# Kernel tuning notes

Measured on AMD Instinct MI355X. Metric: run time of the kernel, lower is better.

Reference implementation:

```python
"""Hybrid decoder block: one residual layer of a trunk whose token mixers run in parallel on a shared RMS-normalised input and are merged by per-channel sigmoid gates (Griffin-style), followed by a PEER product-key expert channel mixer.

Inputs:  x (BATCH, SEQ, D_MODEL) residual stream, mem (BATCH, MEM_LEN, D_MODEL) memory tokens, plus per-layer parameters stacked on a leading DEPTH axis.
Output:  (BATCH, SEQ, D_MODEL).

Mixer branches (all fed by ONE combined input projection of the normalised input):
  A  stick-breaking attention (8 heads x 64): no softmax, no positions, strictly causal.
  B  dilated sliding-window attention (12 heads x 64 in 3 groups of 4 with (window, dilation) = (128,1),(512,4),(2048,16)),
     keys gathered by stride, QK-norm + ALiBi, groups merged per position by their softmax denominators -> 4 heads x 64.
  C  memory cross-attention (4 heads x 128) into MEM_LEN memory tokens, QK-norm, no positional term.
Each branch -> own D_MODEL-wide projection, gated by sigmoid(h W_gate + b), summed, then one output projection.
"""
import jax, jax.numpy as jnp
from jax import lax

D_MODEL = 1024
BATCH = 8
SEQ = 2048
DEPTH = 1

MEM_LEN = 256
HEAD_DIM = 64
Q_BLOCK = 128
EPS = 1e-6
SB_HEADS = 8
SB_WIDTH = SB_HEADS * HEAD_DIM
DIL_CONFIG = ((128, 1), (512, 4), (2048, 16))
N_DIL_GROUPS = 3
DIL_HEADS_PER_GROUP = 4
DIL_HEADS = N_DIL_GROUPS * DIL_HEADS_PER_GROUP
DIL_WIDTH = DIL_HEADS * HEAD_DIM
DIL_OUT_WIDTH = DIL_HEADS_PER_GROUP * HEAD_DIM
DIL_STREAM_KEYS = 128
ALIBI_MAX_BIAS = 8.0
MEM_HEADS = 4
MEM_HEAD_DIM = 128
MEM_WIDTH = MEM_HEADS * MEM_HEAD_DIM
N_BRANCHES = 3
IN_WIDTH = 3 * SB_WIDTH + 3 * DIL_WIDTH + MEM_WIDTH
IN_SPLITS = (SB_WIDTH, 2 * SB_WIDTH, 3 * SB_WIDTH,
             3 * SB_WIDTH + DIL_WIDTH, 3 * SB_WIDTH + 2 * DIL_WIDTH, 3 * SB_WIDTH + 3 * DIL_WIDTH)
PEER_HEADS = 8
PEER_KEYS = 128
PEER_EXPERTS = PEER_KEYS * PEER_KEYS
PEER_TOPK = 16
PEER_QDIM = 256
PEER_HALF = PEER_QDIM // 2
PEER_CHUNK = 128


def rms_norm(x, g):
    xf = x.astype(jnp.float32)
    y = xf * lax.rsqrt(jnp.mean(xf * xf, axis=-1, keepdims=True) + EPS)
    return (y * g.astype(jnp.float32)).astype(x.dtype)


def alibi_slopes(n):
    return jnp.exp2(-ALIBI_MAX_BIAS * jnp.arange(1, n + 1, dtype=jnp.float32) / n)


def stick_breaking_attention(q, k, v):
    B, H, S, dh = q.shape
    nb = S // Q_BLOCK
    q_blocks = q.reshape(B, H, nb, Q_BLOCK, dh).transpose(2, 0, 1, 3, 4)
    kpos = jnp.arange(S)
    scale = dh ** -0.5

    def block(args):
        q_blk, n = args
        z = jnp.einsum('bhqd,bhkd->bhqk', q_blk, k).astype(jnp.float32) * scale
        qpos = n * Q_BLOCK + jnp.arange(Q_BLOCK)
        past = kpos[None, :] < qpos[:, None]
        log_keep = jnp.where(past, jax.nn.log_sigmoid(-z), 0.0)
        between = lax.cumsum(log_keep, axis=3, reverse=True) - log_keep
        a = jnp.where(past, jnp.exp(jax.nn.log_sigmoid(z) + between), 0.0)
        return jnp.einsum('bhqk,bhkd->bhqd', a.astype(v.dtype), v)

    o = lax.map(block, (q_blocks, jnp.arange(nb)))
    return o.transpose(1, 2, 0, 3, 4).reshape(B, H, S, dh)


def dilated_group_attention(q, k, v, dilation, slopes):
    B, S, H, dh = q.shape
    L = S // dilation
    nb = -(-L // Q_BLOCK)
    Lp = nb * Q_BLOCK

    def to_streams(t):
        t = t.reshape(B, L, dilation, H, dh).transpose(0, 2, 3, 1, 4)
        t = jnp.pad(t, ((0, 0), (0, 0), (0, 0), (0, Lp - L), (0, 0)))
        return t.reshape(B, dilation, H, nb, Q_BLOCK, dh)

    qs, ks, vs = to_streams(q), to_streams(k), to_streams(v)

    def with_prev(t):
        prev = jnp.pad(t, ((0, 0), (0, 0), (0, 0), (1, 0), (0, 0), (0, 0)))[:, :, :, :nb]
        return jnp.concatenate([prev, t], axis=4)

    kc, vc = with_prev(ks), with_prev(vs)
    qi = jnp.arange(Q_BLOCK)
    kj = jnp.arange(2 * Q_BLOCK) - Q_BLOCK
    gap = qi[:, None] - kj[None, :]
    blk = jnp.arange(nb)
    valid = ((gap >= 0) & (gap <= DIL_STREAM_KEYS))[None] & \
            ((blk[:, None, None] * Q_BLOCK + kj[None, None, :]) >= 0)
    s = jnp.einsum('brhnqd,brhnkd->brhnqk', qs, kc).astype(jnp.float32) * dh ** -0.5
    s = s - slopes[:, None, None, None] * (gap * dilation).astype(jnp.float32)
    s = jnp.where(valid, s, -1e30)
    lse = jax.nn.logsumexp(s, axis=-1)
    p = jnp.exp(s - lse[..., None])
    o = jnp.einsum('brhnqk,brhnkd->brhnqd', p.astype(v.dtype), vc)
    o = o.reshape(B, dilation, H, Lp, dh)[:, :, :, :L].transpose(0, 3, 1, 2, 4).reshape(B, S, H, dh)
    lse = lse.reshape(B, dilation, H, Lp)[..., :L].transpose(0, 3, 1, 2).reshape(B, S, H)
    return o, lse


def dilated_mixture(q, k, v, g_q, g_k):
    q = rms_norm(q, g_q)
    k = rms_norm(k, g_k)
    slopes = alibi_slopes(DIL_HEADS)
    outs, lses = [], []
    for g, (window, dilation) in enumerate(DIL_CONFIG):
        hs = slice(g * DIL_HEADS_PER_GROUP, (g + 1) * DIL_HEADS_PER_GROUP)
        o, lse = dilated_group_attention(q[:, :, hs], k[:, :, hs], v[:, :, hs], dilation, slopes[hs])
        outs.append(o)
        lses.append(lse)
    w = jax.nn.softmax(jnp.stack(lses, axis=2), axis=2)
    o = jnp.stack(outs, axis=2)
    return jnp.sum(w[..., None].astype(o.dtype) * o, axis=2)


def memory_attention(q, mem_h, w_kv, g_q, g_k):
    B, M, _ = mem_h.shape
    kv = (mem_h @ w_kv).reshape(B, M, 2, MEM_HEADS, MEM_HEAD_DIM)
    k = rms_norm(kv[:, :, 0], g_k)
    v = kv[:, :, 1]
    q = rms_norm(q, g_q)
    s = jnp.einsum('bshd,bmhd->bhsm', q, k).astype(jnp.float32) * MEM_HEAD_DIM ** -0.5
    p = jax.nn.softmax(s, axis=-1)
    return jnp.einsum('bhsm,bmhd->bshd', p.astype(v.dtype), v)


def peer_ffn(h, w_q, subkeys, u, v):
    B, S, D = h.shape
    T = B * S
    hf = h.reshape(T, D)
    q = (hf @ w_q).reshape(T, PEER_HEADS, 2, PEER_HALF)
    sc = jnp.einsum('thpd,hpkd->thpk', q, subkeys).astype(jnp.float32)
    s1, i1 = lax.top_k(sc[:, :, 0], PEER_TOPK)
    s2, i2 = lax.top_k(sc[:, :, 1], PEER_TOPK)
    cand = (s1[..., :, None] + s2[..., None, :]).reshape(T, PEER_HEADS, PEER_TOPK * PEER_TOPK)
    cand_idx = (i1[..., :, None] * PEER_KEYS + i2[..., None, :]).reshape(T, PEER_HEADS, PEER_TOPK * PEER_TOPK)
    top_s, pos = lax.top_k(cand, PEER_TOPK)
    idx = jnp.take_along_axis(cand_idx, pos, axis=-1)
    gate = jax.nn.softmax(top_s, axis=-1)
    nc = T // PEER_CHUNK

    def chunk(args):
        hc, ic, gc = args
        act = jax.nn.gelu(jnp.einsum('chkd,cd->chk', u[ic], hc).astype(jnp.float32), approximate=False)
        w = (gc * act).astype(h.dtype)
        return jnp.einsum('chk,chkd->cd', w, v[ic])

    out = lax.map(chunk, (hf.reshape(nc, PEER_CHUNK, D),
                          idx.reshape(nc, PEER_CHUNK, PEER_HEADS, PEER_TOPK),
                          gate.reshape(nc, PEER_CHUNK, PEER_HEADS, PEER_TOPK)))
    return out.reshape(B, S, D)


def setup_inputs(seed: int = 0) -> dict:
    key = jax.random.key(seed)
    ks = jax.random.split(key, 24)
    D = D_MODEL

    def nrm(k, shape, scale):
        return jax.random.normal(k, shape, jnp.float32) * scale

    def gain(k, n):
        return 1.0 + 0.02 * jax.random.normal(k, (DEPTH, n), jnp.float32)

    return {
        'x': nrm(ks[0], (BATCH, SEQ, D), 1.0),
        'mem': nrm(ks[1], (BATCH, MEM_LEN, D), 1.0),
        'g_mix': gain(ks[2], D),
        'g_mem': gain(ks[3], D),
        'w_in': nrm(ks[4], (DEPTH, D, IN_WIDTH), D ** -0.5),
        'w_mem_kv': nrm(ks[5], (DEPTH, D, 2 * MEM_WIDTH), D ** -0.5),
        'g_q_dil': gain(ks[6], HEAD_DIM),
        'g_k_dil': gain(ks[7], HEAD_DIM),
        'g_q_mem': gain(ks[8], MEM_HEAD_DIM),
        'g_k_mem': gain(ks[9], MEM_HEAD_DIM),
        'w_o_sb': nrm(ks[10], (DEPTH, SB_WIDTH, D), SB_WIDTH ** -0.5),
        'w_o_dil': nrm(ks[11], (DEPTH, DIL_OUT_WIDTH, D), DIL_OUT_WIDTH ** -0.5),
        'w_o_mem': nrm(ks[12], (DEPTH, MEM_WIDTH, D), MEM_WIDTH ** -0.5),
        'w_gate': nrm(ks[13], (DEPTH, D, N_BRANCHES * D), D ** -0.5),
        'b_gate': nrm(ks[14], (DEPTH, N_BRANCHES * D), 0.02),
        'w_out': nrm(ks[15], (DEPTH, D, D), D ** -0.5),
        'g_ffn': gain(ks[16], D),
        'w_peer_q': nrm(ks[17], (DEPTH, D, PEER_HEADS * PEER_QDIM), D ** -0.5),
        'peer_subkeys': nrm(ks[18], (DEPTH, PEER_HEADS, 2, PEER_KEYS, PEER_HALF), PEER_HALF ** -0.5),
        'peer_u': nrm(ks[19], (DEPTH, PEER_EXPERTS, D), D ** -0.5),
        'peer_v': nrm(ks[20], (DEPTH, PEER_EXPERTS, D), (PEER_HEADS * PEER_TOPK) ** -0.5),
    }


def reference(x, mem, g_mix, g_mem, w_in, w_mem_kv, g_q_dil, g_k_dil, g_q_mem, g_k_mem,
              w_o_sb, w_o_dil, w_o_mem, w_gate, b_gate, w_out, g_ffn, w_peer_q,
              peer_subkeys, peer_u, peer_v):
    B, S, D = x.shape
    for l in range(DEPTH):
        h = rms_norm(x, g_mix[l])
        proj = h @ w_in[l]
        sb_q, sb_k, sb_v, d_q, d_k, d_v, m_q = jnp.split(proj, IN_SPLITS, axis=-1)

        def sb_heads(t):
            return t.reshape(B, S, SB_HEADS, HEAD_DIM).transpose(0, 2, 1, 3)

        y_sb = stick_breaking_attention(sb_heads(sb_q), sb_heads(sb_k), sb_heads(sb_v))
        y_sb = y_sb.transpose(0, 2, 1, 3).reshape(B, S, SB_WIDTH) @ w_o_sb[l]

        def dil_heads(t):
            return t.reshape(B, S, DIL_HEADS, HEAD_DIM)

        y_dil = dilated_mixture(dil_heads(d_q), dil_heads(d_k), dil_heads(d_v), g_q_dil[l], g_k_dil[l])
        y_dil = y_dil.reshape(B, S, DIL_OUT_WIDTH) @ w_o_dil[l]

        mem_h = rms_norm(mem, g_mem[l])
        y_mem = memory_attention(m_q.reshape(B, S, MEM_HEADS, MEM_HEAD_DIM), mem_h, w_mem_kv[l],
                                 g_q_mem[l], g_k_mem[l])
        y_mem = y_mem.reshape(B, S, MEM_WIDTH) @ w_o_mem[l]

        gates = jax.nn.sigmoid(h @ w_gate[l] + b_gate[l]).reshape(B, S, N_BRANCHES, D)
        merged = gates[:, :, 0] * y_sb + gates[:, :, 1] * y_dil + gates[:, :, 2] * y_mem
        x = x + merged @ w_out[l]

        h2 = rms_norm(x, g_ffn[l])
        x = x + peer_ffn(h2, w_peer_q[l], peer_subkeys[l], peer_u[l], peer_v[l])
    return x
```

## Files before the change

kernel.hip:

```cpp
#include <hip/hip_runtime.h>
#include <hip/hip_cooperative_groups.h>
#include <stdint.h>
#include <cstdio>
namespace cg = cooperative_groups;

#ifndef PROBE_DUP
#define PROBE_DUP 0
#endif
#ifndef MK_FUSED
#define MK_FUSED 1
#endif

typedef unsigned short u16;
typedef __attribute__((ext_vector_type(8))) short bf16x8;
typedef __attribute__((ext_vector_type(16))) float f32x16;
typedef __attribute__((ext_vector_type(2))) float f32x2;
typedef __attribute__((ext_vector_type(2))) __bf16 bf16x2_t;

#define DI __device__ __forceinline__
#define NTHR 512
#define WPB 8

constexpr int T_ = 16384;
constexpr size_t MB = 1048576;
// ... 295 lines not shown
    }
    int token = tok0 + row, b = token / SL, t = token % SL;
    int pp = (t % r) * Lr + t / r;
    u16* dst = base + ((size_t)(b * H + head0 + hl) * SL + pp) * HD + d0;
    *reinterpret_cast<uint4*>(dst) = pack8(v);
  }
}
template <int HD, bool BLOCKED>
DI void epi_transposed(const float* Cs, u16* base, int H, int head0, int r, int SL, int tok0, int tid) {
  const int b = tok0 / SL, t0 = tok0 % SL, Lr = SL / r;
#pragma unroll 2
  for (int pass = 0; pass < 8; ++pass) {
    int u = tid + 512 * pass, col = u & 127, cj = u >> 7, c = cj % r, j = cj / r;
    float v[8];
#pragma unroll
    for (int e = 0; e < 8; ++e) v[e] = Cs[(c + r * (8 * j + e)) * CLD + col];
    int hl = col / HD, d = col % HD;
    int pp = c * Lr + t0 / r + 8 * j;
    u16* dst = BLOCKED ? base + ((size_t)(b * H + head0 + hl) * (SL >> 5) + (pp >> 5)) * (HD * 32) + d * 32 + (pp & 31)
                       : base + ((size_t)(b * H + head0 + hl) * HD + d) * SL + pp;
    *reinterpret_cast<uint4*>(dst) = pack8(v);
  }
}

DI void transpose_tile(const float* src, int N, u16* dst, int dst_ld, int tk, int tn, float* tile) {
  const int tid = threadIdx.x;
#pragma unroll
  for (int i = 0; i < 2; ++i) {
    int r = (tid >> 4) + 32 * i, c4 = (tid & 15) * 4;
    float4 v = *reinterpret_cast<const float4*>(src + (size_t)(tk * 64 + r) * N + tn * 64 + c4);
    tile[r * 65 + c4] = v.x; tile[r * 65 + c4 + 1] = v.y; tile[r * 65 + c4 + 2] = v.z; tile[r * 65 + c4 + 3] = v.w;
  }
  __syncthreads();
  {
    int nn = (tid >> 3), kc = (tid & 7) * 8;
    float v[8];
#pragma unroll
    for (int j = 0; j < 8; ++j) v[j] = tile[(kc + j) * 65 + nn];
    *reinterpret_cast<uint4*>(dst + (size_t)(tn * 64 + nn) * dst_ld + tk * 64 + kc) = pack8(v);
  }
  __syncthreads();
}
DI void rmsnorm_row(const float* src, const float* gain, u16* dst) {
  const int lane = threadIdx.x & 63;
  float4 v[4];
  float ss = 0.f;
#pragma unroll
  for (int i = 0; i < 4; ++i) {
    v[i] = *reinterpret_cast<const float4*>(src + i * 256 + lane * 4);
    ss += v[i].x * v[i].x + v[i].y * v[i].y + v[i].z * v[i].z + v[i].w * v[i].w;
  }
  ss = wave_sum(ss);
  float rstd = rsqrtf(ss * (1.f / 1024.f) + 1e-6f);
#pragma unroll
  for (int i = 0; i < 4; ++i) {
    float4 g = *reinterpret_cast<const float4*>(gain + i * 256 + lane * 4);
    uint2 o; o.x = pack2(v[i].x * rstd * g.x, v[i].y * rstd * g.y); o.y = pack2(v[i].z * rstd * g.z, v[i].w * rstd * g.w);
    *reinterpret_cast<uint2*>(dst + i * 256 + lane * 4) = o;
  }
}
DI void fp8_row(const float* src, unsigned char* dst, float* inv_scale) {
  const int lane = threadIdx.x & 63;
  float4 v[4];
  float am = 0.f;
#pragma unroll
  for (int i = 0; i < 4; ++i) {
    v[i] = *reinterpret_cast<const float4*>(src + lane * 16 + i * 4);
    am = fmaxf(am, fmaxf(fmaxf(fabsf(v[i].x), fabsf(v[i].y)), fmaxf(fabsf(v[i].z), fabsf(v[i].w))));
  }
#pragma unroll
  for (int o = 32; o; o >>= 1) am = fmaxf(am, __shfl_xor(am, o));
  float e = (am > 0.f) ? floorf(log2f(256.f / am)) : 0.f;
  e = fminf(fmaxf(e, -100.f), 100.f);
  const float sc = exp2f(e);
  uint4 o;
  unsigned* ow = reinterpret_cast<unsigned*>(&o);
#pragma unroll
  for (int i = 0; i < 4; ++i) {
    int w = __builtin_amdgcn_cvt_pk_fp8_f32(v[i].x * sc, v[i].y * sc, 0, false);
    w = __builtin_amdgcn_cvt_pk_fp8_f32(v[i].z * sc, v[i].w * sc, w, true);
    ow[i] = (unsigned)w;
  }
  *reinterpret_cast<uint4*>(dst + lane * 16) = o;
  if (lane == 0) *inv_scale = exp2f(-e);
}
DI void rmsnorm_row2(const float* s0, const float* g0, u16* d0, const float* s1, const float* g1, u16* d1) {
  const int lane = threadIdx.x & 63;
  float4 a[4], b[4];
#pragma unroll
  for (int i = 0; i < 4; ++i) { a[i] = *reinterpret_cast<const float4*>(s0 + i * 256 + lane * 4); b[i] = *reinterpret_cast<const float4*>(s1 + i * 256 + lane * 4); }
  float sa = 0.f, sb = 0.f;
#pragma unroll
  for (int i = 0; i < 4; ++i) {
    sa += a[i].x * a[i].x + a[i].y * a[i].y + a[i].z * a[i].z + a[i].w * a[i].w;
    sb += b[i].x * b[i].x + b[i].y * b[i].y + b[i].z * b[i].z + b[i].w * b[i].w;
  }
#pragma unroll
  for (int o = 32; o; o >>= 1) { sa += __shfl_xor(sa, o); sb += __shfl_xor(sb, o); }
  const float ra = rsqrtf(sa * (1.f / 1024.f) + 1e-6f), rb = rsqrtf(sb * (1.f / 1024.f) + 1e-6f);
#pragma unroll
  for (int i = 0; i < 4; ++i) {
    float4 ga = *reinterpret_cast<const float4*>(g0 + i * 256 + lane * 4);
    float4 gb = *reinterpret_cast<const float4*>(g1 + i * 256 + lane * 4);
    uint2 o; o.x = pack2(a[i].x * ra * ga.x, a[i].y * ra * ga.y); o.y = pack2(a[i].z * ra * ga.z, a[i].w * ra * ga.w);
    *reinterpret_cast<uint2*>(d0 + i * 256 + lane * 4) = o;
    o.x = pack2(b[i].x * rb * gb.x, b[i].y * rb * gb.y); o.y = pack2(b[i].z * rb * gb.z, b[i].w * rb * gb.w);
    *reinterpret_cast<uint2*>(d1 + i * 256 + lane * 4) = o;
  }
}
DI void fp8_row2(const float* s0, unsigned char* d0, float* i0, const float* s1, unsigned char* d1, float* i1) {
  const int lane = threadIdx.x & 63;
  float4 a[4], b[4];
#pragma unroll
  for (int i = 0; i < 4; ++i) { a[i] = *reinterpret_cast<const float4*>(s0 + lane * 16 + i * 4); b[i] = *reinterpret_cast<const float4*>(s1 + lane * 16 + i * 4); }
  float ma = 0.f, mb = 0.f;
#pragma unroll
  for (int i = 0; i < 4; ++i) {
    ma = fmaxf(ma, fmaxf(fmaxf(fabsf(a[i].x), fabsf(a[i].y)), fmaxf(fabsf(a[i].z), fabsf(a[i].w))));
    mb = fmaxf(mb, fmaxf(fmaxf(fabsf(b[i].x), fabsf(b[i].y)), fmaxf(fabsf(b[i].z), fabsf(b[i].w))));
  }
#pragma unroll
  for (int o = 32; o; o >>= 1) { ma = fmaxf(ma, __shfl_xor(ma, o)); mb = fmaxf(mb, __shfl_xor(mb, o)); }
  float ea = (ma > 0.f) ? floorf(log2f(256.f / ma)) : 0.f, eb = (mb > 0.f) ? floorf(log2f(256.f / mb)) : 0.f;
  ea = fminf(fmaxf(ea, -100.f), 100.f); eb = fminf(fmaxf(eb, -100.f), 100.f);
  const float sca = exp2f(ea), scb = exp2f(eb);
  uint4 oa, ob;
  unsigned* wa = reinterpret_cast<unsigned*>(&oa); unsigned* wb = reinterpret_cast<unsigned*>(&ob);
#pragma unroll
  for (int i = 0; i < 4; ++i) {
    int w = __builtin_amdgcn_cvt_pk_fp8_f32(a[i].x * sca, a[i].y * sca, 0, false);
    w = __builtin_amdgcn_cvt_pk_fp8_f32(a[i].z * sca, a[i].w * sca, w, true);
    wa[i] = (unsigned)w;
    w = __builtin_amdgcn_cvt_pk_fp8_f32(b[i].x * scb, b[i].y * scb, 0, false);
    w = __builtin_amdgcn_cvt_pk_fp8_f32(b[i].z * scb, b[i].w * scb, w, true);
    wb[i] = (unsigned)w;
  }
  *reinterpret_cast<uint4*>(d0 + (size_t)(lane >> 3) * (16384 * 128) + (lane & 7) * 16) = oa;
  *reinterpret_cast<uint4*>(d1 + (size_t)(lane >> 3) * (16384 * 128) + (lane & 7) * 16) = ob;
  if (lane == 0) { *i0 = exp2f(-ea); *i1 = exp2f(-eb); }
}
DI void convert_range(const float* src, u16* dst, size_t n8, size_t start, size_t stride) {
  for (size_t i = start; i < n8; i += stride) {
    float4 a = *reinterpret_cast<const float4*>(src + i * 8);
    float4 b = *reinterpret_cast<const float4*>(src + i * 8 + 4);
    uint4 o; o.x = pack2(a.x, a.y); o.y = pack2(a.z, a.w); o.z = pack2(b.x, b.y); o.w = pack2(b.z, b.w);
    *reinterpret_cast<uint4*>(dst + i * 8) = o;
  }
}

__device__ void phase0(const Params& p, int bid, int nb, char* smem) {
  float* tile = reinterpret_cast<float*>(smem);
  char* ws = p.ws;
  const int NTT = 1088 + 768 + 256 + 128 + 64 + 128 + 256 + 512;
  for (int it = bid; it < NTT; it += nb) {
    int i = it;
    const float* src; int N; u16* dst; int ld;
    if (i < 1088) { src = p.w_in; N = 4352; dst = (u16*)(ws + OFF_WINT); ld = 1024; }
    else if ((i -= 1088) < 768) { src = p.w_gate; N = 3072; dst = (u16*)(ws + OFF_WGT); ld = 1024; }
    else if ((i -= 768) < 256) { src = p.w_mem_kv; N = 1024; dst = (u16*)(ws + OFF_WKVT); ld = 1024; }
    else if ((i -= 256) < 128) { src = p.w_o_sb; N = 1024; dst = (u16*)(ws + OFF_WOT); ld = 1280; }
    else if ((i -= 128) < 64) { src = p.w_o_dil; N = 1024; dst = (u16*)(ws + OFF_WOT) + 512; ld = 1280; }
    else if ((i -= 64) < 128) { src = p.w_o_mem; N = 1024; dst = (u16*)(ws + OFF_WOT) + 768; ld = 1280; }
    else if ((i -= 128) < 256) { src = p.w_out; N = 1024; dst = (u16*)(ws + OFF_WOUTT); ld = 1024; }
    else { i -= 256; src = p.w_peer_q; N = 2048; dst = (u16*)(ws + OFF_WPQT); ld = 1024; }
    int ntn = N / 64;
    transpose_tile(src, N, dst, ld, i / ntn, i % ntn, tile);
  }
  const int w = __builtin_amdgcn_readfirstlane(threadIdx.x >> 6);
  u16* hbf = (u16*)((char*)p.out + OUT_OFF_H);
  u16* memh = (u16*)((char*)p.out + OUT_OFF_MEMH);
  {
    const int stride = nb * WPB;
    for (int row = bid * WPB + w; row < T_ + 2048; row += 2 * stride) {
      const int r1 = row + stride;
      const float* s0 = (row < T_) ? p.x + (size_t)row * 1024 : p.mem + (size_t)(row - T_) * 1024;
      const float* g0 = (row < T_) ? p.g_mix : p.g_mem;
      u16* d0 = (row < T_) ? hbf + (size_t)row * 1024 : memh + (size_t)(row - T_) * 1024;
      if (r1 < T_ + 2048) {
        const float* s1 = (r1 < T_) ? p.x + (size_t)r1 * 1024 : p.mem + (size_t)(r1 - T_) * 1024;
        const float* g1 = (r1 < T_) ? p.g_mix : p.g_mem;
        u16* d1 = (r1 < T_) ? hbf + (size_t)r1 * 1024 : memh + (size_t)(r1 - T_) * 1024;
        rmsnorm_row2(s0, g0, d0, s1, g1, d1);
      } else rmsnorm_row(s0, g0, d0);
    }
  }
  convert_range(p.subkeys, (u16*)(ws + OFF_SUBK), 262144 / 8, (size_t)bid * NTHR + threadIdx.x, (size_t)nb * NTHR);
  float* usc = (float*)(ws + OFF_USC);
  if (nb * 70 < 16384)
  for (int row = bid * WPB + w; row < 16384; row += nb * WPB)
    fp8_row2(p.peer_u + (size_t)row * 1024, (unsigned char*)(ws + OFF_U8) + (size_t)row * 128, usc + row * 2,
             p.peer_v + (size_t)row * 1024, (unsigned char*)(ws + OFF_V8) + (size_t)row * 128, usc + row * 2 + 1);
}

DI void p1_epilogue(const Params& p, char* ws, const float* Cs, int c0, int tok0, int kv, int tid) {
  if (!kv) {
    if (c0 < 512) epi_rowmajor<64, false>(Cs, (u16*)(ws + OFF_QSB), 8, c0 / 64, nullptr, 0.125f, 1, 2048, tok0, tid);
    else if (c0 < 1024) epi_rowmajor<64, false>(Cs, (u16*)(ws + OFF_KSB), 8, (c0 - 512) / 64, nullptr, 1.f, 1, 2048, tok0, tid);
    else if (c0 < 1536) epi_transposed<64, true>(Cs, (u16*)(ws + OFF_VTSB), 8, (c0 - 1024) / 64, 1, 2048, tok0, tid);
    else if (c0 < 2304) { int h0 = (c0 - 1536) / 64; epi_rowmajor<64, true>(Cs, (u16*)(ws + OFF_QD), 12, h0, p.g_q_dil, 0.125f, 1 << (2 * (h0 >> 2)), 2048, tok0, tid); }
    else if (c0 < 3072) { int h0 = (c0 - 2304) / 64; epi_rowmajor<64, true>(Cs, (u16*)(ws + OFF_KD), 12, h0, p.g_k_dil, 1.f, 1 << (2 * (h0 >> 2)), 2048, tok0, tid); }
    else if (c0 < 3840) { int h0 = (c0 - 3072) / 64; epi_transposed<64, true>(Cs, (u16*)(ws + OFF_VTD), 12, h0, 1 << (2 * (h0 >> 2)), 2048, tok0, tid); }
    else epi_rowmajor<128, true>(Cs, (u16*)(ws + OFF_QM), 4, (c0 - 3840) / 128, p.g_q_mem, 0.08838834764831845f, 1, 2048, tok0, tid);
  } else {
    if (c0 < 512) epi_rowmajor<128, true>(Cs, (u16*)(ws + OFF_KM), 4, c0 / 128, p.g_k_mem, 1.f, 1, 256, tok0, tid);
    else epi_transposed<128, false>(Cs, (u16*)(ws + OFF_VTM), 4, (c0 - 512) / 128, 1, 256, tok0, tid);
  }
}
__device__ void phase1(const Params& p, int bid, int nb, char* smem) {
  char* ws = p.ws;
  float* Cs = reinterpret_cast<float*>(smem);
  const u16* hbf = (const u16*)((char*)p.out + OUT_OFF_H);
  const u16* memh = (const u16*)((char*)p.out + OUT_OFF_MEMH);
  const int xcd = bid & 7, lb = bid >> 3, nlb = (nb + 7 - xcd) >> 3;
  for (int li = lb; li < 128; li += nlb) {
    const int tid = launder(threadIdx.x);
    f32x16 acc[4][2];
    zero_acc8(acc);
    const int tm = li >> 1, tn = 2 * xcd + (li & 1);
    gemm_mainloop8(acc, LdPlain{hbf + (size_t)tm * 256 * 1024, 1024}, LdPlain{(const u16*)(ws + OFF_WINT) + (size_t)tn * 256 * 1024, 1024}, 1024, smem, tid);
#pragma unroll 1
    for (int bj = 0; bj < 2; ++bj) {
      stage_half(acc, Cs, tid, bj);
      __syncthreads();
      p1_epilogue(p, ws, Cs, tn * 256 + bj * 128, tm * 256, 0, tid);
      __syncthreads();
    }
  }
  for (int hi = lb; hi < 24; hi += nlb) {
    const int tid = launder(threadIdx.x);
    f32x16 acc[2][2];
#pragma unroll
    for (int a = 0; a < 2; ++a)
#pragma unroll
      for (int b = 0; b < 2; ++b) acc[a][b] = zero16();
    int kv, tm, c0;
    if (hi < 16) { kv = 0; tm = 8 * xcd + (hi >> 1); c0 = 16 * 256 + (hi & 1) * 128; }
    else { kv = 1; tm = xcd; c0 = (hi - 16) * 128; }
    if (!kv) gemm_mainloop(acc, LdPlain{hbf + (size_t)tm * 256 * 1024, 1024}, LdPlain{(const u16*)(ws + OFF_WINT) + (size_t)c0 * 1024, 1024}, 1024, smem, tid);
    else gemm_mainloop(acc, LdPlain{memh + (size_t)tm * 256 * 1024, 1024}, LdPlain{(const u16*)(ws + OFF_WKVT) + (size_t)c0 * 1024, 1024}, 1024, smem, tid);
    stage_acc(acc, Cs, tid);
    __syncthreads();
    p1_epilogue(p, ws, Cs, c0, tm * 256, kv, tid);
    __syncthreads();
  }
}

DI void pack_p(const float* a, bf16x8& p0, bf16x8& p1) {
  uint4 u0 = pack8(a), u1 = pack8(a + 8);
  p0 = as_bf16x8(u0); p1 = as_bf16x8(u1);
}
DI void write_ot(const f32x16& o, float scale, u16* rowp, int db, int h) {
#pragma unroll
  for (int g = 0; g < 4; ++g) {
    uint2 v; v.x = pack2(o[4 * g] * scale, o[4 * g + 1] * scale); v.y = pack2(o[4 * g + 2] * scale, o[4 * g + 3] * scale);
    *reinterpret_cast<uint2*>(rowp + 32 * db + 8 * g + 4 * h) = v;
  }
}

#define KV_DECL uint4 sk0, sk1, sk2, sk3, sv0, sv1, sv2, sv3;
#define KV_FETCH(Kb, Vb, key0) { \
    const char* kp_ = reinterpret_cast<const char*>(Kb) + (uint32_t)((key0) * 128 + lane * 16); \
    const char* vp_ = reinterpret_cast<const char*>(Vb) + (uint32_t)(((key0) >> 5) * 4096 + lane * 16); \
    sk0 = *reinterpret_cast<const uint4*>(kp_); sk1 = *reinterpret_cast<const uint4*>(kp_ + 1024); \
    sk2 = *reinterpret_cast<const uint4*>(kp_ + 2048); sk3 = *reinterpret_cast<const uint4*>(kp_ + 3072); \
    sv0 = *reinterpret_cast<const uint4*>(vp_); sv1 = *reinterpret_cast<const uint4*>(vp_ + 1024); \
    sv2 = *reinterpret_cast<const uint4*>(vp_ + 2048); sv3 = *reinterpret_cast<const uint4*>(vp_ + 3072); }
#define KV_PARK(lk) { \
    char* lv_ = (lk) + 4096; const int kr_ = lane >> 3, kc_ = lane & 7, vd_ = lane >> 2, vq_ = lane & 3; \
    *reinterpret_cast<uint4*>((lk) + swz(kr_, kc_)) = sk0; *reinterpret_cast<uint4*>((lk) + swz(kr_ + 8, kc_)) = sk1; \
    *reinterpret_cast<uint4*>((lk) + swz(kr_ + 16, kc_)) = sk2; *reinterpret_cast<uint4*>((lk) + swz(kr_ + 24, kc_)) = sk3; \
    *reinterpret_cast<uint4*>(lv_ + vd_ * 64 + ((vq_ ^ ((vd_ >> 2) & 3)) << 4)) = sv0; \
    *reinterpret_cast<uint4*>(lv_ + (vd_ + 16) * 64 + ((vq_ ^ (((vd_ + 16) >> 2) & 3)) << 4)) = sv1; \
    *reinterpret_cast<uint4*>(lv_ + (vd_ + 32) * 64 + ((vq_ ^ (((vd_ + 32) >> 2) & 3)) << 4)) = sv2; \
    *reinterpret_cast<uint4*>(lv_ + (vd_ + 48) * 64 + ((vq_ ^ (((vd_ + 48) >> 2) & 3)) << 4)) = sv3; }
DI void kv_frags(bf16x8 (&kf)[4], bf16x8 (&vf)[2][2], const char* lk, int pin, int n, int h) {
  const char* lv = lk + 4096;
#pragma unroll
  for (int ks = 0; ks < 4; ++ks) kf[ks] = *reinterpret_cast<const bf16x8*>(lk + swz(pin, 4 * h + ks));
#pragma unroll
  for (int db = 0; db < 2; ++db)
#pragma unroll
    for (int s = 0; s < 2; ++s) {
      const int d = 32 * db + n;
      vf[db][s] = *reinterpret_cast<const bf16x8*>(lv + d * 64 + (((2 * s + h) ^ ((d >> 2) & 3)) << 4));
    }
}

__device__ void sb_task(const char* ws, char* outb, char* lk, int b, int hd, int qt) {
  const int lane = threadIdx.x & 63, n = lane & 31, h = lane >> 5;
  const u16* Qb = (const u16*)(ws + OFF_QSB) + (size_t)(b * 8 + hd) * 2048 * 64;
  const u16* Kb = (const u16*)(ws + OFF_KSB) + (size_t)(b * 8 + hd) * 2048 * 64;
  const u16* Vb = (const u16*)(ws + OFF_VTSB) + (size_t)(b * 8 + hd) * 64 * 2048;
  const int q0 = qt * 32;
  bf16x8 qf[4];
#pragma unroll
  for (int ks = 0; ks < 4; ++ks) qf[ks] = ld16(Qb + (uint32_t)((q0 + n) * 64 + 32 * h + 8 * ks));
  f32x16 o0 = zero16(), o1 = zero16();
  float carry = 0.f;
  const int pin = pi32(n);
  KV_DECL
  KV_FETCH(Kb, Vb, q0)
  for (int kb = qt; kb >= 0; --kb) {
    KV_PARK(lk)
    KV_FETCH(Kb, Vb, (kb > 0 ? kb - 1 : 0) * 32)
    bf16x8 kf[4], vf[2][2];
    kv_frags(kf, vf, lk, pin, n, h);
    f32x16 z = zero16();
// ... 560 lines not shown
    HX[0] = f32x2{bf_lo(pxa.x), bf_hi(pxa.x)}; HX[1] = f32x2{bf_lo(pxa.y), bf_hi(pxa.y)}; HX[2] = f32x2{bf_lo(pxa.z), bf_hi(pxa.z)}; HX[3] = f32x2{bf_lo(pxa.w), bf_hi(pxa.w)}; \
    HX[4] = f32x2{bf_lo(pxb.x), bf_hi(pxb.x)}; HX[5] = f32x2{bf_lo(pxb.y), bf_hi(pxb.y)}; HX[6] = f32x2{bf_lo(pxb.z), bf_hi(pxb.z)}; HX[7] = f32x2{bf_lo(pxb.w), bf_hi(pxb.w)}; \
    if ((tt) + nwv < T_) P7B_PREFETCH((tt) + nwv) \
    __builtin_amdgcn_fence(__ATOMIC_RELEASE, "wavefront"); __builtin_amdgcn_wave_barrier(); \
    _Pragma("unroll") for (int it = 0; it < 16; ++it) { const int e_ = LB[it * 8 + j]; BUF[it] = *reinterpret_cast<const uint4*>(U8 + (uint32_t)(e_ * 128 + c * 16)); } }
#define P7B_COMP(BUF, HX, tt) { \
    float d_[16]; \
    _Pragma("unroll") for (int it = 0; it < 16; ++it) { \
      f32x2 d2 = cvt8(BUF[it].x, false) * HX[0]; \
      d2 += cvt8(BUF[it].x, true) * HX[1]; d2 += cvt8(BUF[it].y, false) * HX[2]; d2 += cvt8(BUF[it].y, true) * HX[3]; \
      d2 += cvt8(BUF[it].z, false) * HX[4]; d2 += cvt8(BUF[it].z, true) * HX[5]; d2 += cvt8(BUF[it].w, false) * HX[6]; d2 += cvt8(BUF[it].w, true) * HX[7]; \
      d_[it] = d2.x + d2.y; } \
    float e_[8]; \
    _Pragma("unroll") for (int i = 0; i < 8; ++i) { float mine = c2 ? d_[i + 8] : d_[i], snd = c2 ? d_[i] : d_[i + 8]; e_[i] = mine + DPP_F(snd, 0x141); } \
    float f_[4]; \
    _Pragma("unroll") for (int i = 0; i < 4; ++i) { float mine = c1 ? e_[i + 4] : e_[i], snd = c1 ? e_[i] : e_[i + 4]; f_[i] = mine + DPP_F(snd, 0x4E); } \
    float g_[2]; \
    _Pragma("unroll") for (int i = 0; i < 2; ++i) { float mine = c0 ? f_[i + 2] : f_[i], snd = c0 ? f_[i] : f_[i + 2]; g_[i] = mine + DPP_F(snd, 0xB1); } \
    PD[(size_t)(tt) * 128 + itb * 8 + j] = g_[0]; PD[(size_t)(tt) * 128 + (itb + 1) * 8 + j] = g_[1]; }
  int t = lwv;
  uint4 bA[16], bB[16];
  f32x2 hA[8], hB[8];
  if (t < T_) { P7B_PREFETCH(t) P7B_STAGE(lidx0, bA, hA, t) }
  for (; t < T_; t += 2 * nwv) {
    const int t1 = t + nwv, t2 = t + 2 * nwv;
    if (t1 < T_) P7B_STAGE(lidx1, bB, hB, t1)
    P7B_COMP(bA, hA, t)
    if (t1 < T_) {
      if (t2 < T_) P7B_STAGE(lidx0, bA, hA, t2)
      P7B_COMP(bB, hB, t1)
    }
  }
}

__device__ void phase7b2(const Params& p, int bid, int nb) {
  char* ws = p.ws;
  const int lane = threadIdx.x & 63, w = __builtin_amdgcn_readfirstlane(threadIdx.x >> 6);
  const float* USC = (const float*)(ws + OFF_USC);
  const float* rowss = (const float*)(ws + OFF_ROWSS);
  const int* LIDX = (const int*)(ws + OFF_LIDX);
  const float* GATE = (const float*)(ws + OFF_GATE);
  const float* PD = (const float*)(ws + OFF_PD);
  float* WF = (float*)(ws + OFF_WFIN);
  for (int t = bid * WPB + w; t < T_; t += nb * WPB) {
    const int e0 = LIDX[(size_t)t * 128 + lane], e1 = LIDX[(size_t)t * 128 + 64 + lane];
    const float g0 = GATE[(size_t)t * 128 + lane], g1 = GATE[(size_t)t * 128 + 64 + lane];
    float d0 = 0.f, d1 = 0.f;
#pragma unroll
    for (int x = 0; x < 8; ++x) { d0 += PD[((size_t)x * T_ + t) * 128 + lane]; d1 += PD[((size_t)x * T_ + t) * 128 + 64 + lane]; }
    const float pss = (lane < 8) ? rowss[(size_t)t * 8 + lane] : 0.f;
    const float rstd = rsqrtf(wave_sum(pss) * (1.f / 1024.f) + 1e-6f);
    const float2 sc0 = *reinterpret_cast<const float2*>(USC + (size_t)e0 * 2);
    const float2 sc1 = *reinterpret_cast<const float2*>(USC + (size_t)e1 * 2);
    const float da = d0 * rstd * sc0.x, db = d1 * rstd * sc1.x;
    const float acta = 0.5f * da * (1.f + erff(da * 0.70710678118654752f));
    const float actb = 0.5f * db * (1.f + erff(db * 0.70710678118654752f));
    float sa = g0, sb = g1;
    DPP_ADDF(sa, 0xB1); DPP_ADDF(sa, 0x4E); DPP_ADDF(sa, 0x141); DPP_ADDF(sa, 0x140);
    DPP_ADDF(sb, 0xB1); DPP_ADDF(sb, 0x4E); DPP_ADDF(sb, 0x141); DPP_ADDF(sb, 0x140);
    WF[(size_t)t * 128 + lane] = (g0 / sa) * acta * sc0.y;
    WF[(size_t)t * 128 + 64 + lane] = (g1 / sb) * actb * sc1.y;
  }
}

__device__ void phase7c(const Params& p, int bid, int nb, char* smem, float* dstbase) {
  char* ws = p.ws;
  const int lane = threadIdx.x & 63, w = __builtin_amdgcn_readfirstlane(threadIdx.x >> 6);
  int* lidx0 = reinterpret_cast<int*>(smem) + w * 1536;
  int* lidx1 = lidx0 + 128;
  float* lw0 = reinterpret_cast<float*>(smem) + w * 1536 + 256;
  float* lw1 = lw0 + 128;
  float* red = reinterpret_cast<float*>(smem) + w * 1536 + 512;
  const int* LIDX = (const int*)(ws + OFF_LIDX);
  const float* WF = (const float*)(ws + OFF_WFIN);
  const int xs = bid & 7;
  const unsigned char* V8 = (const unsigned char*)(ws + OFF_V8) + (size_t)xs * (16384 * 128);
  const int lwv = (bid >> 3) * WPB + w, nwv = ((nb + 7 - xs) >> 3) * WPB;
  const int j = lane >> 3, c = lane & 7;
  const uint32_t coff = (uint32_t)(xs * 128 + c * 16);
  int pe0 = 0, pe1 = 0; float pw0 = 0.f, pw1 = 0.f;
#define P7C_PREFETCH(tt) { pe0 = LIDX[(size_t)(tt) * 128 + lane]; pe1 = LIDX[(size_t)(tt) * 128 + 64 + lane]; \
    pw0 = WF[(size_t)(tt) * 128 + lane]; pw1 = WF[(size_t)(tt) * 128 + 64 + lane]; }
#define P7C_STAGE(LB, LWB, BUF, tt) { \
    LB[lane] = pe0; LB[lane + 64] = pe1; LWB[lane] = pw0; LWB[lane + 64] = pw1; \
    if ((tt) + nwv < T_) P7C_PREFETCH((tt) + nwv) \
    __builtin_amdgcn_fence(__ATOMIC_RELEASE, "wavefront"); __builtin_amdgcn_wave_barrier(); \
    _Pragma("unroll") for (int it = 0; it < 16; ++it) { const int e_ = LB[it * 8 + j]; BUF[it] = *reinterpret_cast<const uint4*>(V8 + (uint32_t)(e_ * 128 + c * 16)); } }
#define P7C_COMP(LWB, BUF, tt) { \
    f32x2 acc[8]; \
    _Pragma("unroll") for (int q = 0; q < 8; ++q) acc[q] = f32x2{0.f, 0.f}; \
    _Pragma("unroll") for (int it = 0; it < 16; ++it) { \
      const float wk_ = LWB[it * 8 + j]; const f32x2 w2 = f32x2{wk_, wk_}; \
      acc[0] += w2 * cvt8(BUF[it].x, false); acc[1] += w2 * cvt8(BUF[it].x, true); \
      acc[2] += w2 * cvt8(BUF[it].y, false); acc[3] += w2 * cvt8(BUF[it].y, true); \
      acc[4] += w2 * cvt8(BUF[it].z, false); acc[5] += w2 * cvt8(BUF[it].z, true); \
      acc[6] += w2 * cvt8(BUF[it].w, false); acc[7] += w2 * cvt8(BUF[it].w, true); } \
    _Pragma("unroll") for (int q = 0; q < 4; ++q) \
      *reinterpret_cast<float4*>(red + j * 128 + c * 16 + q * 4) = make_float4(acc[2 * q].x, acc[2 * q].y, acc[2 * q + 1].x, acc[2 * q + 1].y); \
    __builtin_amdgcn_fence(__ATOMIC_RELEASE, "wavefront"); __builtin_amdgcn_wave_barrier(); \
    float2 sum = *reinterpret_cast<const float2*>(red + 2 * lane); \
    _Pragma("unroll") for (int jj = 1; jj < 8; ++jj) { float2 v = *reinterpret_cast<const float2*>(red + jj * 128 + 2 * lane); sum.x += v.x; sum.y += v.y; } \
    const size_t o = (size_t)(tt) * 1024 + xs * 128 + 2 * lane; \
    float2 x0 = *reinterpret_cast<const float2*>(p.out + o); \
    x0.x += sum.x; x0.y += sum.y; \
    *reinterpret_cast<float2*>(dstbase + o) = x0; \
    __builtin_amdgcn_fence(__ATOMIC_RELEASE, "wavefront"); __builtin_amdgcn_wave_barrier(); }
  int t = lwv;
  uint4 bA[16], bB[16];
  if (t < T_) { P7C_PREFETCH(t) P7C_STAGE(lidx0, lw0, bA, t) }
  for (; t < T_; t += 2 * nwv) {
    const int t1 = t + nwv, t2 = t + 2 * nwv;
    if (t1 < T_) P7C_STAGE(lidx1, lw1, bB, t1)
    P7C_COMP(lw0, bA, t)
    if (t1 < T_) {
      if (t2 < T_) P7C_STAGE(lidx0, lw0, bA, t2)
      P7C_COMP(lw1, bB, t1)
    }
  }
}

#define XB_TMO      128
#define XB_XCNT(j)  (256  + 64 * (j))
#define XB_XSUB(j)  (1280 + 64 * (j))
#define XB_XGEN(j)  (2304 + 64 * (j))
#define XB_TOP      3328
#define XB_TOPGEN   3392
#define XCD_BAR_WORDS 3456
#define XB_SPIN_CAP (1u << 20)
#define LAS __attribute__((address_space(3)))
DI unsigned xb_ld(unsigned* p)              { return __hip_atomic_load(p, __ATOMIC_RELAXED, __HIP_MEMORY_SCOPE_AGENT); }
DI unsigned xb_add(unsigned* p, unsigned v) { return __hip_atomic_fetch_add(p, v, __ATOMIC_RELAXED, __HIP_MEMORY_SCOPE_AGENT); }
DI unsigned xb_xcc_id() { return (unsigned)__builtin_amdgcn_s_getreg((3 << 11) | 20) & 0xFu; }
#define XB_SPIN(cond, bar) do { unsigned _sp = 0; while (cond) { __builtin_amdgcn_s_sleep(1); \
    if ((++_sp & 255u) == 0u) { if (xb_ld(&(bar)[XB_TMO])) break; if (_sp > XB_SPIN_CAP) { atomicAdd(&(bar)[XB_TMO], 1u); break; } } } } while (0)
struct XcdBarrier { unsigned* bar; unsigned x; volatile LAS unsigned* st; };
DI XcdBarrier xcd_barrier_post(unsigned* bar, volatile LAS unsigned* st) {
  XcdBarrier b; b.bar = bar; b.x = xb_xcc_id(); b.st = st;
  if (threadIdx.x == 0) (void)xb_add(&bar[XB_XCNT(b.x)], 1u);
  return b;
}
DI void xcd_barrier_complete(unsigned* bar, unsigned x, unsigned& nloc, unsigned& nx) {
  const unsigned G = gridDim.x * gridDim.y * gridDim.z;
  unsigned sum, cnt, mine, sp = 0u;
  for (;;) {
    sum = 0u; cnt = 0u; mine = 0u;
#pragma unroll
    for (unsigned j = 0; j < 16; ++j) { const unsigned c = xb_ld(&bar[XB_XCNT(j)]); sum += c; cnt += (c > 0u) ? 1u : 0u; mine = (j == x) ? c : mine; }
    if (sum == G) break;
    __builtin_amdgcn_s_sleep(1);
    if ((++sp & 255u) == 0u) { if (xb_ld(&bar[XB_TMO])) break; if (sp > XB_SPIN_CAP) { atomicAdd(&bar[XB_TMO], 1u); break; } }
  }
  nloc = mine > 0u ? mine : 1u; nx = cnt > 0u ? cnt : 1u;
}
DI void xcd_barrier(const XcdBarrier& b, const Params* fp = nullptr, int fill = -1, int bid = 0, int nb = 1) {
  asm volatile("s_waitcnt vmcnt(0)" ::: "memory");
  __syncthreads();
  if (fill >= 0 && threadIdx.x >= 64) {
    const int wv = __builtin_amdgcn_readfirstlane(threadIdx.x >> 6);
    const int slot = fill * 7 + (wv - 1);
    float* usc = (float*)(fp->ws + OFF_USC);
#pragma unroll 1
    for (int j = 0; j < 2; ++j) {
      const int r = (slot * nb + bid) * 2 + j;
      if (r < 16384)
        fp8_row2(fp->peer_u + (size_t)r * 1024, (unsigned char*)(fp->ws + OFF_U8) + (size_t)r * 128, usc + r * 2,
                 fp->peer_v + (size_t)r * 1024, (unsigned char*)(fp->ws + OFF_V8) + (size_t)r * 128, usc + r * 2 + 1);
    }
  }
  if (threadIdx.x == 0) {
    unsigned* bar = b.bar;
    __builtin_amdgcn_s_waitcnt(0);
    unsigned nloc = b.st[0], nx = b.st[1];
    if (nloc == 0u) { xcd_barrier_complete(bar, b.x, nloc, nx); b.st[0] = nloc; b.st[1] = nx; }
    const unsigned old = xb_add(&bar[XB_XSUB(b.x)], 1u);
    const unsigned gen = old / nloc;
    if (old + 1u == (gen + 1u) * nloc) {
      __builtin_amdgcn_fence(__ATOMIC_RELEASE, "agent");
      asm volatile("s_waitcnt vmcnt(0)" ::: "memory");
      const unsigned og = xb_add(&bar[XB_TOP], 1u);
      const unsigned tg = og / nx;
      if (og + 1u == (tg + 1u) * nx) xb_add(&bar[XB_TOPGEN], 1u);
      else XB_SPIN(xb_ld(&bar[XB_TOPGEN]) == tg, bar);
      __builtin_amdgcn_fence(__ATOMIC_ACQUIRE, "agent");
      xb_add(&bar[XB_XGEN(b.x)], 1u);
      asm volatile("s_waitcnt vmcnt(0)" ::: "memory");
    } else {
      XB_SPIN(xb_ld(&bar[XB_XGEN(b.x)]) == gen, bar);
      __builtin_amdgcn_fence(__ATOMIC_ACQUIRE, "agent");
      asm volatile("s_waitcnt vmcnt(0)" ::: "memory");
    }
  }
  __syncthreads();
}

constexpr int SMEM_BYTES = 3 * STAGE_BYTES;

#if MK_FUSED
__global__ void __launch_bounds__(NTHR, 2) mega_kernel(Params p) {
  __shared__ __attribute__((aligned(16))) char smem[SMEM_BYTES];
  cg::grid_group grid = cg::this_grid();
  __shared__ uint4 xb_words;
  if (threadIdx.x == 0) xb_words = make_uint4(0u, 0u, 0u, 0u);
  __syncthreads();
  (void)xcd_barrier_post((unsigned*)(p.ws + OFF_BAR), (volatile LAS unsigned*)&xb_words);
  const int bid = blockIdx.x, nb = gridDim.x;
#define XBAR() { XcdBarrier xb_; xb_.bar = (unsigned*)(p.ws + OFF_BAR); xb_.x = xb_xcc_id(); xb_.st = (volatile LAS unsigned*)&xb_words; xcd_barrier(xb_); }
#define RUNP(ph, call) { int nrep_ = launder_s((PROBE_DUP & (1 << ph)) ? 2 : 1); _Pragma("unroll 1") for (int rep_ = 0; rep_ < nrep_; ++rep_) { call; XBAR() } }
#define XBARF(bi) { XcdBarrier xb_; xb_.bar = (unsigned*)(p.ws + OFF_BAR); xb_.x = xb_xcc_id(); xb_.st = (volatile LAS unsigned*)&xb_words; \
                    xcd_barrier(xb_, &p, (nb * 70 >= 16384) ? (bi) : -1, bid, nb); }
  phase0(p, bid, nb, smem); XBARF(0)
  phase1(p, bid, nb, smem); XBARF(1)
  phase2(p, bid, nb, smem); XBARF(2)
  phase2b(p, bid, nb); XBARF(3)
  phase3(p, bid, nb, smem); XBARF(4)
  RUNP(5, phase4(p, bid, nb, smem))
  RUNP(7, phase6(p, bid, nb, smem))
  phase7a(p, bid, nb, smem); XBAR()
  phase7b(p, bid, nb, smem); XBAR()
  phase7b2(p, bid, nb); XBAR()
  phase7c(p, bid, nb, smem, p.out);
  if (p.ws == nullptr) grid.sync();
}
#else
#define PHASE_KERNEL(name, call) \
  __global__ void __launch_bounds__(NTHR, 2) name(Params p) { \
    __shared__ __attribute__((aligned(16))) char smem[SMEM_BYTES]; \
    const int bid = blockIdx.x, nb = gridDim.x; (void)smem; call; }
PHASE_KERNEL(k_p0, phase0(p, bid, nb, smem))
PHASE_KERNEL(k_p1, phase1(p, bid, nb, smem))
PHASE_KERNEL(k_p2, phase2(p, bid, nb, smem))
PHASE_KERNEL(k_p2b, phase2b(p, bid, nb))
PHASE_KERNEL(k_p3, phase3(p, bid, nb, smem))
PHASE_KERNEL(k_p4, phase4(p, bid, nb, smem))
PHASE_KERNEL(k_p6, phase6(p, bid, nb, smem))
PHASE_KERNEL(k_p7a, phase7a(p, bid, nb, smem))
PHASE_KERNEL(k_p7b, phase7b(p, bid, nb, smem))
PHASE_KERNEL(k_p7b2, phase7b2(p, bid, nb))
PHASE_KERNEL(k_p7c, phase7c(p, bid, nb, smem, p.out))
#endif

extern "C" void kernel_launch(void* const* d_in, const int* in_sizes, int n_in, void* d_out, int out_size, void* d_ws,
                              size_t ws_size, hipStream_t stream) {
  Params p{};
  p.x = (const float*)d_in[0]; p.mem = (const float*)d_in[1]; p.g_mix = (const float*)d_in[2]; p.g_mem = (const float*)d_in[3];
  p.w_in = (const float*)d_in[4]; p.w_mem_kv = (const float*)d_in[5]; p.g_q_dil = (const float*)d_in[6]; p.g_k_dil = (const float*)d_in[7];
  p.g_q_mem = (const float*)d_in[8]; p.g_k_mem = (const float*)d_in[9]; p.w_o_sb = (const float*)d_in[10]; p.w_o_dil = (const float*)d_in[11];
  p.w_o_mem = (const float*)d_in[12]; p.w_gate = (const float*)d_in[13]; p.b_gate = (const float*)d_in[14]; p.w_out = (const float*)d_in[15];
  p.g_ffn = (const float*)d_in[16]; p.w_peer_q = (const float*)d_in[17]; p.subkeys = (const float*)d_in[18]; p.peer_u = (const float*)d_in[19];
  p.peer_v = (const float*)d_in[20];
  p.out = (float*)d_out; p.ws = (char*)d_ws;
#if MK_FUSED
  static int grid_blocks = 0;
  if (!grid_blocks) {
    int dev = 0, cus = 0, per_cu = 0;
    hipGetDevice(&dev);
    hipDeviceGetAttribute(&cus, hipDeviceAttributeMultiprocessorCount, dev);
    hipOccupancyMaxActiveBlocksPerMultiprocessor(&per_cu, mega_kernel, NTHR, 0);
    per_cu = 1;
    grid_blocks = (cus * per_cu) & ~7;
  }
  hipMemsetAsync((char*)d_ws + OFF_BAR, 0, XCD_BAR_WORDS * sizeof(unsigned), stream);
  void* args[] = {&p};
  hipError_t e = hipLaunchCooperativeKernel((void*)mega_kernel, dim3(grid_blocks), dim3(NTHR), args, 0, stream);
  if (e != hipSuccess) fprintf(stderr, "cooperative launch failed: %s (grid %d)\n", hipGetErrorString(e), grid_blocks);
#else
  const int G = 512;
  k_p0<<<G, NTHR, 0, stream>>>(p);
  k_p1<<<G, NTHR, 0, stream>>>(p);
  k_p2<<<G, NTHR, 0, stream>>>(p);
  k_p2b<<<G, NTHR, 0, stream>>>(p);
  k_p3<<<G, NTHR, 0, stream>>>(p);
  k_p4<<<G, NTHR, 0, stream>>>(p);
  k_p6<<<G, NTHR, 0, stream>>>(p);
  k_p7a<<<G, NTHR, 0, stream>>>(p);
  k_p7b<<<G, NTHR, 0, stream>>>(p);
  k_p7b2<<<G, NTHR, 0, stream>>>(p);
  k_p7c<<<G, NTHR, 0, stream>>>(p);
#endif
}
```

Baseline: 1.190 ms.

## Defer non-input weight transposes into barrier-fill slack of early phases

Phase0 now transposes only the input-projection weights and the mem-KV weights when the grid is large enough. The remaining weight transposes (gate, branch output projections, output, PEER query) move into the spare waves that already run during the first two grid barriers, using a new per-wave transpose that works in its own slice of shared memory. The aim is to shorten the critical phase0 path and hide the transpose work inside barrier wait time. It depends on the slot/tile index mapping covering every tile before a later phase reads it, and on per-wave shared-memory slices not overlapping data that is still live.

```diff
diff --git a/kernel.hip b/kernel.hip
--- a/kernel.hip
+++ b/kernel.hip
@@ -471,7 +471,9 @@
   float* tile = reinterpret_cast<float*>(smem);
   char* ws = p.ws;
   const int NTT = 1088 + 768 + 256 + 128 + 64 + 128 + 256 + 512;
+  const bool late_in_fill = (nb * 70 >= 16384) && (nb * 14 >= 1856);
   for (int it = bid; it < NTT; it += nb) {
+    if (late_in_fill && !(it < 1088 || (it >= 1856 && it < 2112))) continue;
     int i = it;
     const float* src; int N; u16* dst; int ld;
     if (i < 1088) { src = p.w_in; N = 4352; dst = (u16*)(ws + OFF_WINT); ld = 1024; }
@@ -1338,13 +1340,49 @@
   }
   nloc = mine > 0u ? mine : 1u; nx = cnt > 0u ? cnt : 1u;
 }
-DI void xcd_barrier(const XcdBarrier& b, const Params* fp = nullptr, int fill = -1, int bid = 0, int nb = 1) {
+DI void wave_transpose_tile(const float* src, int N, u16* dst, int dst_ld, int tk, int tn, float* tile) {
+  const int lane = threadIdx.x & 63;
+  const int r0 = lane >> 4, c4 = (lane & 15) * 4;
+  const float* sp = src + (size_t)(tk * 64 + r0) * N + tn * 64 + c4;
+#pragma unroll
+  for (int i = 0; i < 16; ++i) {
+    const float4 v = *reinterpret_cast<const float4*>(sp + (size_t)(4 * i) * N);
+    float* t0 = tile + (r0 + 4 * i) * 65 + c4;
+    t0[0] = v.x; t0[1] = v.y; t0[2] = v.z; t0[3] = v.w;
+  }
+  __builtin_amdgcn_fence(__ATOMIC_RELEASE, "wavefront");
+  __builtin_amdgcn_wave_barrier();
+  const int n0 = lane >> 3, kc = (lane & 7) * 8;
+#pragma unroll
+  for (int i = 0; i < 8; ++i) {
+    const float* tp = tile + kc * 65 + n0 + 8 * i;
+    uint4 o;
+    o.x = pack2(tp[0], tp[65]); o.y = pack2(tp[2 * 65], tp[3 * 65]); o.z = pack2(tp[4 * 65], tp[5 * 65]); o.w = pack2(tp[6 * 65], tp[7 * 65]);
+    *reinterpret_cast<uint4*>(dst + (size_t)(tn * 64 + n0 + 8 * i) * dst_ld + tk * 64 + kc) = o;
+  }
+  __builtin_amdgcn_fence(__ATOMIC_RELEASE, "wavefront");
+  __builtin_amdgcn_wave_barrier();
+}
+#define WT_RANGE(T, START, COUNT, SRC, NN, DST, LD) if ((T) >= (START) && (T) < (START) + (COUNT)) { const int i_ = (T) - (START); \
+    wave_transpose_tile(SRC, NN, DST, LD, i_ / ((NN) / 64), i_ % ((NN) / 64), wtile); }
+DI void xcd_barrier(const XcdBarrier& b, const Params* fp = nullptr, int fill = -1, int bid = 0, int nb = 1, char* fsmem = nullptr) {
   asm volatile("s_waitcnt vmcnt(0)" ::: "memory");
   __syncthreads();
   if (fill >= 0 && threadIdx.x >= 64) {
     const int wv = __builtin_amdgcn_readfirstlane(threadIdx.x >> 6);
     const int slot = fill * 7 + (wv - 1);
     float* usc = (float*)(fp->ws + OFF_USC);
+    if (fill < 2 && nb * 14 >= 1856) {
+      float* wtile = reinterpret_cast<float*>(fsmem) + wv * (64 * 65 + 16);
+      char* ws_ = fp->ws;
+      const int t = slot * nb + bid;
+      WT_RANGE(t, 0, 768, fp->w_gate, 3072, (u16*)(ws_ + OFF_WGT), 1024)
+      WT_RANGE(t, 768, 128, fp->w_o_sb, 1024, (u16*)(ws_ + OFF_WOT), 1280)
+      WT_RANGE(t, 896, 64, fp->w_o_dil, 1024, (u16*)(ws_ + OFF_WOT) + 512, 1280)
+      WT_RANGE(t, 960, 128, fp->w_o_mem, 1024, (u16*)(ws_ + OFF_WOT) + 768, 1280)
+      WT_RANGE(t, 1088, 256, fp->w_out, 1024, (u16*)(ws_ + OFF_WOUTT), 1024)
+      WT_RANGE(t, 1344, 512, fp->w_peer_q, 2048, (u16*)(ws_ + OFF_WPQT), 1024)
+    }
 #pragma unroll 1
     for (int j = 0; j < 2; ++j) {
       const int r = (slot * nb + bid) * 2 + j;
@@ -1393,7 +1431,7 @@
 #define XBAR() { XcdBarrier xb_; xb_.bar = (unsigned*)(p.ws + OFF_BAR); xb_.x = xb_xcc_id(); xb_.st = (volatile LAS unsigned*)&xb_words; xcd_barrier(xb_); }
 #define RUNP(ph, call) { int nrep_ = launder_s((PROBE_DUP & (1 << ph)) ? 2 : 1); _Pragma("unroll 1") for (int rep_ = 0; rep_ < nrep_; ++rep_) { call; XBAR() } }
 #define XBARF(bi) { XcdBarrier xb_; xb_.bar = (unsigned*)(p.ws + OFF_BAR); xb_.x = xb_xcc_id(); xb_.st = (volatile LAS unsigned*)&xb_words; \
-                    xcd_barrier(xb_, &p, (nb * 70 >= 16384) ? (bi) : -1, bid, nb); }
+                    xcd_barrier(xb_, &p, (nb * 70 >= 16384) ? (bi) : -1, bid, nb, smem); }
   phase0(p, bid, nb, smem); XBARF(0)
   phase1(p, bid, nb, smem); XBARF(1)
   phase2(p, bid, nb, smem); XBARF(2)
```

New measurement: 1.189 ms. About the same (-0.1%).
